# Kernel optimization log

Hardware: AMD Instinct MI355X
Metric: run time of the kernel (lower is better)

## Reference

```python
"""Hybrid diffusion / flow-matching backbone: DEPTH layers over latent tokens with an un-noised context prefix.

Inputs:
  x      (BATCH, SEQ, D_MODEL)      noisy latent tokens (flattened grid, row = t // GRID_W, col = t % GRID_W)
  c      (BATCH, D_MODEL)           per-sample conditioning vector (timestep + pooled condition)
  ctx    (BATCH, CTX_LEN, D_MODEL)  context tokens (no grid, no positions)
  c_ctx  (D_MODEL,)                 learned constant modulation vector for context tokens
  plus per-layer parameters stacked over layers.
Output: latent stream (BATCH, SEQ, D_MODEL).

Even layers: windowed GQA with sink logits + 2-D axial rotary (latent queries also read all context keys)
  in parallel with a short gated depthwise convolution, one combined in-projection, one out-projection.
Odd layers: multi-scale centred pooling mixer in parallel with grouped 2-D Fourier mixing.
Every layer: sandwich RMSNorm + adaLN shift/scale/gate, followed by a gated ConvFFN.
"""
import jax, jax.numpy as jnp
from jax import lax

D_MODEL = 1024
BATCH = 8
SEQ = 2048
DEPTH = 4

GRID_W = 64
CTX_LEN = 256
EPS = 1e-6
N_Q_HEADS = 8
N_KV_HEADS = 2
HEAD_DIM = 64
WINDOW = 128
BLOCK = 128
ROPE_BASE = 10000.0
SCONV_DIM = 512
SCONV_WIDTH = 3
POOL_DIM = 512
N_POOL_GROUPS = 4
POOL_GROUP = POOL_DIM // N_POOL_GROUPS
POOL_WINDOWS = (2, 4, 8, 16)
FFT_DIM = 512
N_FFT_GROUPS = 4
FFT_GROUP = FFT_DIM // N_FFT_GROUPS
D_FF = 2816
FFN_CONV_WIDTH = 3

Q_DIM = N_Q_HEADS * HEAD_DIM
KV_DIM = N_KV_HEADS * HEAD_DIM
ATT_IN = Q_DIM + 2 * KV_DIM + 3 * SCONV_DIM
EVEN_SPLITS = (Q_DIM, Q_DIM + KV_DIM, Q_DIM + 2 * KV_DIM, Q_DIM + 2 * KV_DIM + SCONV_DIM, Q_DIM + 2 * KV_DIM + 2 * SCONV_DIM)
MIX_OUT_EVEN = Q_DIM + SCONV_DIM
MIX_IN_ODD = POOL_DIM + FFT_DIM
N_EVEN = (DEPTH + 1) // 2
N_ODD = DEPTH // 2


def rmsnorm(x, g):
    xf = x.astype(jnp.float32)
    y = xf * lax.rsqrt(jnp.mean(xf * xf, axis=-1, keepdims=True) + EPS)
    return (y * g.astype(jnp.float32)).astype(x.dtype)


def dwconv_centred(u, w):
    k = w.shape[0]
    half = k // 2
    t = u.shape[1]
    up = jnp.pad(u, ((0, 0), (half, k - 1 - half), (0, 0)))
    return sum(up[:, j:j + t] * w[j] for j in range(k))


def _rotate(x, ang):
    f = ang.shape[-1]
    cos = jnp.cos(ang)[:, None, :].astype(x.dtype)
    sin = jnp.sin(ang)[:, None, :].astype(x.dtype)
    x1, x2 = x[..., :f], x[..., f:]
    return jnp.concatenate([x1 * cos - x2 * sin, x2 * cos + x1 * sin], axis=-1)


def rope_2d(x, row, col):
    half = HEAD_DIM // 2
    nf = half // 2
    inv = ROPE_BASE ** (-jnp.arange(nf, dtype=jnp.float32) / nf)
    ang_r = row.astype(jnp.float32)[:, None] * inv
    ang_c = col.astype(jnp.float32)[:, None] * inv
    return jnp.concatenate([_rotate(x[..., :half], ang_r), _rotate(x[..., half:], ang_c)], axis=-1)


def sink_softmax(logits, sink_b):
    m = jnp.maximum(jnp.max(logits, axis=-1, keepdims=True), sink_b)
    e = jnp.exp(logits - m)
    return e / (jnp.sum(e, axis=-1, keepdims=True) + jnp.exp(sink_b - m))


def window_attention(q, k, v, kc, vc, sink):
    b, s = q.shape[:2]
    nb = s // BLOCK
    g = N_Q_HEADS // N_KV_HEADS
    scale = HEAD_DIM ** -0.5
    qb = q.reshape(b, nb, BLOCK, N_KV_HEADS, g, HEAD_DIM)

    def band(t):
        tp = jnp.pad(t, ((0, 0), (BLOCK, BLOCK), (0, 0), (0, 0))).reshape(b, nb + 2, BLOCK, N_KV_HEADS, HEAD_DIM)
        return jnp.concatenate([tp[:, :-2], tp[:, 1:-1], tp[:, 2:]], axis=2)

    kb, vb = band(k), band(v)
    s_win = jnp.einsum('bnqhgd,bnkhd->bnhgqk', qb, kb).astype(jnp.float32) * scale
    qpos = jnp.arange(nb)[:, None] * BLOCK + jnp.arange(BLOCK)[None, :]
    kpos = jnp.arange(nb)[:, None] * BLOCK - BLOCK + jnp.arange(3 * BLOCK)[None, :]
    valid = (jnp.abs(qpos[:, :, None] - kpos[:, None, :]) <= WINDOW) & (kpos[:, None, :] >= 0) & (kpos[:, None, :] < s)
    s_win = jnp.where(valid[None, :, None, None, :, :], s_win, -jnp.inf)
    s_ctx = jnp.einsum('bnqhgd,blhd->bnhgql', qb, kc).astype(jnp.float32) * scale
    sink_b = sink.astype(jnp.float32).reshape(1, 1, N_KV_HEADS, g, 1, 1)
    p = sink_softmax(jnp.concatenate([s_win, s_ctx], axis=-1), sink_b).astype(v.dtype)
    o = (jnp.einsum('bnhgqk,bnkhd->bnqhgd', p[..., :3 * BLOCK], vb)
         + jnp.einsum('bnhgql,blhd->bnqhgd', p[..., 3 * BLOCK:], vc))
    return o.reshape(b, s, Q_DIM)


def context_attention(q, k, v, sink):
    b, l = q.shape[:2]
    g = N_Q_HEADS // N_KV_HEADS
    qg = q.reshape(b, l, N_KV_HEADS, g, HEAD_DIM)
    s = jnp.einsum('blhgd,bmhd->bhglm', qg, k).astype(jnp.float32) * (HEAD_DIM ** -0.5)
    sink_b = sink.astype(jnp.float32).reshape(1, N_KV_HEADS, g, 1, 1)
    p = sink_softmax(s, sink_b).astype(v.dtype)
    o = jnp.einsum('bhglm,bmhd->blhgd', p, v)
    return o.reshape(b, l, Q_DIM)


def even_mixer(hx, hc, w_in, sink, conv_w, w_out, row, col, ctx_out):
    b, s = hx.shape[:2]
    l = hc.shape[1]
    qx, kx, vx, bx, cx, zx = jnp.split(hx @ w_in, EVEN_SPLITS, axis=-1)
    qx = rope_2d(qx.reshape(b, s, N_Q_HEADS, HEAD_DIM), row, col)
    kx = rope_2d(kx.reshape(b, s, N_KV_HEADS, HEAD_DIM), row, col)
    vx = vx.reshape(b, s, N_KV_HEADS, HEAD_DIM)
    if ctx_out:
        qc, kc, vc, bc, cc, zc = jnp.split(hc @ w_in, EVEN_SPLITS, axis=-1)
    else:
        kc, vc = jnp.split(hc @ w_in[:, Q_DIM:Q_DIM + 2 * KV_DIM], 2, axis=-1)
    kc = kc.reshape(b, l, N_KV_HEADS, HEAD_DIM)
    vc = vc.reshape(b, l, N_KV_HEADS, HEAD_DIM)
    ax = window_attention(qx, kx, vx, kc, vc, sink)
    sx = bx * dwconv_centred(cx * zx, conv_w)
    yx = jnp.concatenate([ax, sx], axis=-1) @ w_out
    if not ctx_out:
        return yx, None
    ac = context_attention(qc.reshape(b, l, N_Q_HEADS, HEAD_DIM), kc, vc, sink)
    s_c = bc * dwconv_centred(cc * zc, conv_w)
    yc = jnp.concatenate([ac, s_c], axis=-1) @ w_out
    return yx, yc


def pool_mix(u, w_grp, scale):
    b, t = u.shape[:2]
    uf = u.astype(jnp.float32)
    cs = jnp.pad(jnp.cumsum(uf, axis=1), ((0, 0), (1, 0), (0, 0)))
    pos = jnp.arange(t)
    outs = []
    for gi, w in enumerate(POOL_WINDOWS):
        lo = jnp.clip(pos - w // 2, 0, t)
        hi = jnp.clip(pos + w - w // 2, 0, t)
        sl = slice(gi * POOL_GROUP, (gi + 1) * POOL_GROUP)
        seg = cs[:, :, sl]
        mean = (seg[:, hi] - seg[:, lo]) / (hi - lo).astype(jnp.float32)[:, None]
        outs.append(mean - uf[:, :, sl])
    p = jnp.stack(outs, axis=2).astype(u.dtype)
    y = jnp.einsum('btgc,gcd->btgd', p, w_grp).reshape(b, t, POOL_DIM)
    return y * scale


def fourier_mix(u):
    b, t = u.shape[:2]
    ug = u.astype(jnp.float32).reshape(b, t, N_FFT_GROUPS, FFT_GROUP)
    f = jnp.fft.fftn(ug, axes=(1, 3), norm='ortho').real
    return f.reshape(b, t, FFT_DIM).astype(u.dtype)


def odd_mixer(h, w_in, w_grp, scale, w_out):
    u = h @ w_in
    y = jnp.concatenate([pool_mix(u[..., :POOL_DIM], w_grp, scale), fourier_mix(u[..., POOL_DIM:])], axis=-1)
    return y @ w_out


def conv_ffn(h, w_up, conv_w, w_down):
    gate, val = jnp.split(h @ w_up, 2, axis=-1)
    return (jax.nn.silu(dwconv_centred(gate, conv_w)) * val) @ w_down


def setup_inputs(seed: int = 0) -> dict:
    key = jax.random.key(seed)
    ks = jax.random.split(key, 18)

    def nrm(k, shape, s):
        return jax.random.normal(k, shape, jnp.float32) * s

    return {
        'x': nrm(ks[0], (BATCH, SEQ, D_MODEL), 1.0),
        'c': nrm(ks[1], (BATCH, D_MODEL), 1.0),
        'ctx': nrm(ks[2], (BATCH, CTX_LEN, D_MODEL), 1.0),
        'c_ctx': nrm(ks[3], (D_MODEL,), 1.0),
        'mod_w': nrm(ks[4], (DEPTH, D_MODEL, 6 * D_MODEL), 0.5 * D_MODEL ** -0.5),
        'mod_b': nrm(ks[5], (DEPTH, 6 * D_MODEL), 0.01),
        'norm_g': 1.0 + nrm(ks[6], (DEPTH, 4, D_MODEL), 0.05),
        'att_w_in': nrm(ks[7], (N_EVEN, D_MODEL, ATT_IN), D_MODEL ** -0.5),
        'att_sink': nrm(ks[8], (N_EVEN, N_Q_HEADS), 0.5),
        'sconv_w': nrm(ks[9], (N_EVEN, SCONV_WIDTH, SCONV_DIM), SCONV_WIDTH ** -0.5),
        'att_w_out': nrm(ks[10], (N_EVEN, MIX_OUT_EVEN, D_MODEL), MIX_OUT_EVEN ** -0.5),
        'mix_w_in': nrm(ks[11], (N_ODD, D_MODEL, MIX_IN_ODD), D_MODEL ** -0.5),
        'pool_w_grp': nrm(ks[12], (N_ODD, N_POOL_GROUPS, POOL_GROUP, POOL_GROUP), POOL_GROUP ** -0.5),
        'pool_scale': 1.0 + nrm(ks[13], (N_ODD, POOL_DIM), 0.1),
        'mix_w_out': nrm(ks[14], (N_ODD, MIX_IN_ODD, D_MODEL), MIX_IN_ODD ** -0.5),
        'ffn_w_up': nrm(ks[15], (DEPTH, D_MODEL, 2 * D_FF), D_MODEL ** -0.5),
        'ffn_conv': nrm(ks[16], (DEPTH, FFN_CONV_WIDTH, D_FF), FFN_CONV_WIDTH ** -0.5),
        'ffn_w_down': nrm(ks[17], (DEPTH, D_FF, D_MODEL), D_FF ** -0.5),
    }


def reference(x, c, ctx, c_ctx, mod_w, mod_b, norm_g, att_w_in, att_sink, sconv_w, att_w_out,
              mix_w_in, pool_w_grp, pool_scale, mix_w_out, ffn_w_up, ffn_conv, ffn_w_down):
    s = x.shape[1]
    rows = s // GRID_W
    row = jnp.repeat(jnp.arange(rows), GRID_W)
    col = jnp.tile(jnp.arange(GRID_W), rows)
    silu_c = jax.nn.silu(c)
    silu_cc = jax.nn.silu(c_ctx)
    hctx = ctx
    for i in range(DEPTH):
        even = i % 2 == 0
        ctx_live = any(j % 2 == 0 for j in range(i + 1, DEPTH))
        gains = norm_g[i]
        mod_x = (silu_c @ mod_w[i] + mod_b[i])[:, None, :]
        sh1, sc1, g1, sh2, sc2, g2 = jnp.split(mod_x, 6, axis=-1)
        hx = rmsnorm(x, gains[0]) * (1.0 + sc1) + sh1
        if even or ctx_live:
            mod_c = silu_cc @ mod_w[i] + mod_b[i]
            csh1, csc1, cg1, csh2, csc2, cg2 = jnp.split(mod_c, 6, axis=-1)
            hc = rmsnorm(hctx, gains[0]) * (1.0 + csc1) + csh1
        if even:
            e = i // 2
            yx, yc = even_mixer(hx, hc, att_w_in[e], att_sink[e], sconv_w[e], att_w_out[e], row, col, ctx_live)
        else:
            o = i // 2
            yx = odd_mixer(hx, mix_w_in[o], pool_w_grp[o], pool_scale[o], mix_w_out[o])
            yc = odd_mixer(hc, mix_w_in[o], pool_w_grp[o], pool_scale[o], mix_w_out[o]) if ctx_live else None
        x = x + g1 * rmsnorm(yx, gains[1])
        hx2 = rmsnorm(x, gains[2]) * (1.0 + sc2) + sh2
        x = x + g2 * rmsnorm(conv_ffn(hx2, ffn_w_up[i], ffn_conv[i], ffn_w_down[i]), gains[3])
        if ctx_live:
            hctx = hctx + cg1 * rmsnorm(yc, gains[1])
            hc2 = rmsnorm(hctx, gains[2]) * (1.0 + csc2) + csh2
            hctx = hctx + cg2 * rmsnorm(conv_ffn(hc2, ffn_w_up[i], ffn_conv[i], ffn_w_down[i]), gains[3])
    return x
```

## Files before the change

### kernel.hip

```cpp
#include <hip/hip_runtime.h>
#include <cstdio>
#include <cstdint>

#ifndef MK_PER_PHASE
#define MK_PER_PHASE 0
#endif

#ifndef PROBE_CLASS
#define PROBE_CLASS 0
#endif
#define PROBE_REPS 3
#define GAS __attribute__((address_space(1)))
#define LAS __attribute__((address_space(3)))
typedef unsigned short bf16_t;
typedef short bf16x8 __attribute__((ext_vector_type(8)));
typedef float f32x4 __attribute__((ext_vector_type(4)));
typedef float f32x16 __attribute__((ext_vector_type(16)));
typedef unsigned u32x4 __attribute__((ext_vector_type(4)));
typedef unsigned u32x2 __attribute__((ext_vector_type(2)));
typedef GAS unsigned gu32;
#define RLX_AGENT __ATOMIC_RELAXED, __HIP_MEMORY_SCOPE_AGENT
#define LDS_WAIT() asm volatile("s_waitcnt lgkmcnt(0)" ::: "memory")
#define VM_WAIT() asm volatile("s_waitcnt vmcnt(0)" ::: "memory")

// ... 245 lines not shown
    const int fr = lane & 15, fq = lane >> 4;
    const Job& J = C.j0;
    if (u.slice >= 0) epi_slab(acc, J, u, wr, wc, fr, fq);
    else if (J.kind == K_PLAIN) epi_plain(acc, J, J.row0 + u.pm * BM, J.col0 + u.pn * BM, wr, wc, fr, fq);
    else if (J.kind == K_DFT) epi_plain(acc, J, J.row0 + ((u.pn >> 1) * J.p0 + u.pm) * BM, J.col0 + (u.pn & 1) * BM, wr, wc, fr, fq);
    else if (J.kind == K_ROPE) epi_rope(acc, J, J.row0 + u.pm * BM, J.col0 + u.pn * BM, wr, wc, fr, fq);
    else if (J.kind == K_VT) epi_vt(acc, J, u.pm, u.pn, wr, wc, fr, fq);
    else epi_ffn(acc, J, J.row0 + u.pm * BM, u.pn, wr, wc, fr, fq, lane);
}

__device__ __forceinline__ void gemm_phase(LAS unsigned char* lds, const Call& C, const int tid) {
    const int wid = __builtin_amdgcn_readfirstlane(tid >> 6), lane = tid & 63, wr = wid >> 2, wc = wid & 3, fr = lane & 15, fq = lane >> 4;
    unsigned voffA[2], voffB[2];
#pragma unroll
    for (int i = 0; i < 2; ++i) { int R, Cc; stage_rc(tid * 16 + i * 8192, R, Cc); const int Rb = (R & ~31) + perm32(R & 31);
        voffA[i] = (unsigned)(R * C.lda + Cc) * 2u; voffB[i] = (unsigned)(Rb * C.ldb + Cc) * 2u; }
    const size_t kstep = (size_t)(BK * 2);
    const size_t hstepA = (size_t)HALF * C.lda * 2, hstepB = (size_t)HALF * C.ldb * 2;
    const unsigned ldsw = (unsigned)wid * 1024u;
    const int aoff = lds_byte(wr * 64 + fr, fq * 8), boff = lds_byte(wc * 32 + fr, fq * 8);
#define PG8_SA(b, h) (((b) * 2 + (h)) * HTB)
#define PG8_SB(b, h) ((4 + (b) * 2 + (h)) * HTB)
#define PG8_STAGE(bufoff, gbase, voff) do { _Pragma("unroll") for (int _i = 0; _i < 2; ++_i) { unsigned _vo = (voff)[_i]; asm volatile("" : "+v"(_vo));   \
        __builtin_amdgcn_global_load_lds((const unsigned*)((const char*)(gbase) + _vo), (LAS unsigned*)(lds + (bufoff) + ldsw + _i * 8192), 16, 0, 0); } } while (0)
#define PG8_LDA(dst, b, h) do { _Pragma("unroll") for (int m = 0; m < 4; ++m) _Pragma("unroll") for (int k = 0; k < 2; ++k) dst[m][k] = *(const LAS bf16x8*)(lds + PG8_SA(b, h) + aoff + m * 2048 + k * 1024); } while (0)
#define PG8_LDB(dst, b, h) do { _Pragma("unroll") for (int n = 0; n < 2; ++n) _Pragma("unroll") for (int k = 0; k < 2; ++k) dst[n][k] = *(const LAS bf16x8*)(lds + PG8_SB(b, h) + boff + n * 2048 + k * 1024); } while (0)
#define PG8_MMA(ai, bj, At, Bt) do { __builtin_amdgcn_s_setprio(1); _Pragma("unroll") for (int m = 0; m < 4; ++m) _Pragma("unroll") for (int n = 0; n < 2; ++n) _Pragma("unroll") for (int k = 0; k < 2; ++k) \
        acc[ai][bj][m][n] = __builtin_amdgcn_mfma_f32_16x16x32_bf16(Bt[n][k], At[m][k], acc[ai][bj][m][n], 0, 0, 0); __builtin_amdgcn_s_setprio(0); } while (0)
#define PG8_WAIT_V(n) asm volatile("s_waitcnt vmcnt(" #n ")" ::: "memory")
#define PG8_WAIT_L(n) asm volatile("s_waitcnt lgkmcnt(" #n ")" ::: "memory")
#define PG8_BAR __builtin_amdgcn_s_barrier()
#define PG8_SCHED __builtin_amdgcn_sched_barrier(0)
#define PG8_APTR(u) ((const char*)C.j0.A + (size_t)(u).pm * 2 * hstepA + (size_t)(u).kp0 * (4 * BK))
#define PG8_BPTR(u) ((const char*)C.j0.B + (size_t)(u).pn * 2 * hstepB + (size_t)(u).kp0 * (4 * BK))
    Unit cur, nxt; int ui = 0;
    next_unit(C, 0, cur.pm, cur.pn, cur.kp0, cur.np, cur.slice);
    if (cur.pm < 0) return;
    f32x4 acc[2][2][4][2];
#pragma unroll
    for (int a = 0; a < 2; ++a)
#pragma unroll
        for (int b = 0; b < 2; ++b)
#pragma unroll
            for (int m = 0; m < 4; ++m)
#pragma unroll
                for (int n = 0; n < 2; ++n) acc[a][b][m][n] = (f32x4){0.f, 0.f, 0.f, 0.f};
    bf16x8 At[4][2], B0[2][2], B1[2][2];
    const char* cA = PG8_APTR(cur); const char* cB = PG8_BPTR(cur);
    PG8_STAGE(PG8_SB(0, 0), cB, voffB); PG8_STAGE(PG8_SB(0, 1), cB + hstepB, voffB); PG8_STAGE(PG8_SA(0, 0), cA, voffA); PG8_STAGE(PG8_SA(0, 1), cA + hstepA, voffA);
    if (wr == 1) PG8_BAR;
    PG8_WAIT_V(2); PG8_BAR;
    PG8_STAGE(PG8_SB(1, 0), cB + kstep, voffB); PG8_STAGE(PG8_SA(1, 0), cA + kstep, voffA); PG8_STAGE(PG8_SB(1, 1), cB + hstepB + kstep, voffB);
    PG8_WAIT_V(6); PG8_BAR;
    for (;;) {
        next_unit(C, ui + 1, nxt.pm, nxt.pn, nxt.kp0, nxt.np, nxt.slice);
        const bool has_next = nxt.pm >= 0;
        const char* nA = has_next ? PG8_APTR(nxt) : cA; const char* nB = has_next ? PG8_BPTR(nxt) : cB;
        const int nt = 2 * cur.np;
        for (int t = 0; t < nt; t += 2) {
            const bool last = (t == nt - 2);
            const char* a1 = cA + (size_t)(t + 1) * kstep;
            const char* a2 = last ? nA : cA + (size_t)(t + 2) * kstep; const char* b2 = last ? nB : cB + (size_t)(t + 2) * kstep;
            const char* a3 = a2 + kstep; const char* b3 = b2 + kstep;
            PG8_LDB(B0, 0, 0); PG8_LDB(B1, 0, 1); PG8_SCHED; PG8_LDA(At, 0, 0); PG8_STAGE(PG8_SA(1, 1), a1 + hstepA, voffA);
            PG8_WAIT_V(8); PG8_WAIT_L(0); PG8_BAR; PG8_MMA(0, 0, At, B0); PG8_MMA(0, 1, At, B1); PG8_BAR; PG8_SCHED;
            PG8_LDA(At, 0, 1); PG8_STAGE(PG8_SB(0, 0), b2, voffB); PG8_STAGE(PG8_SB(0, 1), b2 + hstepB, voffB); PG8_STAGE(PG8_SA(0, 0), a2, voffA);
            PG8_WAIT_V(8); PG8_WAIT_L(0); PG8_BAR; PG8_MMA(1, 0, At, B0); PG8_MMA(1, 1, At, B1); PG8_BAR; PG8_SCHED;
            PG8_LDB(B0, 1, 0); PG8_LDB(B1, 1, 1); PG8_SCHED; PG8_LDA(At, 1, 0); PG8_STAGE(PG8_SA(0, 1), a2 + hstepA, voffA);
            PG8_WAIT_V(8); PG8_WAIT_L(0); PG8_BAR; PG8_MMA(0, 0, At, B0); PG8_MMA(0, 1, At, B1); PG8_BAR; PG8_SCHED;
            PG8_LDA(At, 1, 1); PG8_STAGE(PG8_SB(1, 0), b3, voffB); PG8_STAGE(PG8_SB(1, 1), b3 + hstepB, voffB); PG8_STAGE(PG8_SA(1, 0), a3, voffA);
            PG8_WAIT_V(8); PG8_WAIT_L(0); PG8_BAR; PG8_MMA(1, 0, At, B0); PG8_MMA(1, 1, At, B1); PG8_BAR; PG8_SCHED;
        }
        if (wr == 0) PG8_BAR;
        epilogue(acc, C, cur, wr, wc, fr, fq, lane);
        if (!has_next) break;
#pragma unroll
        for (int a = 0; a < 2; ++a)
#pragma unroll
            for (int b = 0; b < 2; ++b)
#pragma unroll
                for (int m = 0; m < 4; ++m)
#pragma unroll
                    for (int n = 0; n < 2; ++n) acc[a][b][m][n] = (f32x4){0.f, 0.f, 0.f, 0.f};
        cur.pm = nxt.pm; cur.pn = nxt.pn; cur.kp0 = nxt.kp0; cur.np = nxt.np; cur.slice = nxt.slice; cA = nA; cB = nB; ++ui;
        if (wr == 1) PG8_BAR;
    }
    PG8_WAIT_V(0);
    PG8_BAR;
#undef PG8_SA
#undef PG8_SB
#undef PG8_STAGE
#undef PG8_LDA
#undef PG8_LDB
#undef PG8_MMA
#undef PG8_WAIT_V
#undef PG8_WAIT_L
#undef PG8_BAR
#undef PG8_SCHED
#undef PG8_APTR
#undef PG8_BPTR
}
}

__device__ __forceinline__ void tr_item(const float* src, int ldn, bf16_t* dst, bf16_t* dst2, int ldk, LAS float* scr, int lane) {
    f32x4 v[8]; const int r8 = lane >> 3, c4 = lane & 7;
#pragma unroll
    for (int i = 0; i < 8; ++i) v[i] = *(const f32x4*)(src + (size_t)(8 * i + r8) * ldn + 4 * c4);
#pragma unroll
    for (int i = 0; i < 8; ++i) { LAS float* w = scr + (8 * i + r8) * 33 + 4 * c4; w[0] = v[i][0]; w[1] = v[i][1]; w[2] = v[i][2]; w[3] = v[i][3]; }
    LDS_WAIT(); asm volatile("" ::: "memory");
    const int c = lane & 7;
#pragma unroll
    for (int j = 0; j < 4; ++j) { const int n = (lane >> 3) + 8 * j; const LAS float* sp = scr + (8 * c) * 33 + n;
        u32x4 o; o.x = cvt_pk_bf16(sp[0 * 33], sp[1 * 33]); o.y = cvt_pk_bf16(sp[2 * 33], sp[3 * 33]); o.z = cvt_pk_bf16(sp[4 * 33], sp[5 * 33]); o.w = cvt_pk_bf16(sp[6 * 33], sp[7 * 33]);
        *(u32x4*)(dst + (size_t)n * ldk + 8 * c) = o; if (dst2) *(u32x4*)(dst2 + (size_t)n * ldk + 8 * c) = o; }
    LDS_WAIT(); asm volatile("" ::: "memory");
}

struct Args { const float* in[18]; float* out; unsigned char* ws; int ph_lo, ph_hi, dry, pad; };

__device__ __forceinline__ void mod_item(LAS unsigned char* lds, const Args& a, int item, int tid) {
    const int l = item >> 6, n0 = 96 * (item & 63);
    const float* cv = a.in[1]; const float* cc = a.in[3]; const float* mw = a.in[4] + (size_t)l * DM * 6144; const float* mb = a.in[5] + l * 6144;
    LAS float* sv = (LAS float*)lds; LAS float* red = (LAS float*)(lds + 40960);
    for (int i = tid; i < 9 * DM; i += NTHR) { const int r = i >> 10, k = i & 1023; const float v = r < 8 ? cv[r * DM + k] : cc[k]; sv[i] = v / (1.0f + __expf(-v)); }
    __syncthreads();
    const int col4 = tid % 24, kg = tid / 24;
    if (kg < 21) {
        f32x4 acc[9];
#pragma unroll
        for (int r = 0; r < 9; ++r) acc[r] = (f32x4){0.f, 0.f, 0.f, 0.f};
#pragma unroll 7
        for (int k = kg; k < DM; k += 21) {
            const f32x4 w = *(const f32x4*)(mw + (size_t)k * 6144 + n0 + 4 * col4);
#pragma unroll
            for (int r = 0; r < 9; ++r) acc[r] += w * sv[r * DM + k];
        }
#pragma unroll
        for (int r = 0; r < 9; ++r)
#pragma unroll
            for (int e = 0; e < 4; ++e) red[(kg * 9 + r) * 96 + 4 * col4 + e] = acc[r][e];
    }
    __syncthreads();
    float* modx = (float*)(a.ws + WS_MODX); float* modc = (float*)(a.ws + WS_MODC);
    for (int idx = tid; idx < 9 * 96; idx += NTHR) {
        const int r = idx / 96, n = idx % 96; float s = mb[n0 + n];
        for (int g = 0; g < 21; ++g) s += red[(g * 9 + r) * 96 + n];
        if (r < 8) modx[((size_t)(l * 8 + r)) * 6144 + n0 + n] = s; else modc[(size_t)l * 6144 + n0 + n] = s;
    }
    __syncthreads();
}

__device__ __forceinline__ void fold_in_item(LAS unsigned char* lds, const Args& a, int item, int tid) {
    const int o = item >> 8, g = (item >> 6) & 3, kc = item & 63;
    const float* W = a.in[11] + (size_t)o * DM * DM; bf16_t* WMI = (bf16_t*)(a.ws + WS_WMI + o * SZ_WMI);
    LAS float* Wl = (LAS float*)lds; const LAS float* tab = (const LAS float*)(lds + LDS_COSTAB);
    LAS float* tc = (LAS float*)(lds + 8192); LAS float* ts = tc + 128;
    if (tid < 128) { tc[tid] = tab[16 * tid]; ts[tid] = tab[(16 * tid - 512) & 2047]; }
#pragma unroll
    for (int i = 0; i < 4; ++i) { const int idx = tid + NTHR * i, kk = idx >> 7, j = idx & 127; Wl[idx] = W[(size_t)(16 * kc + kk) * DM + 512 + 128 * g + j]; }
    __syncthreads();
    const int jp = tid & 127, kq = tid >> 7;
    float ac[4] = {0.f, 0.f, 0.f, 0.f}, as[4] = {0.f, 0.f, 0.f, 0.f};
#pragma unroll 4
    for (int j = 0; j < 128; ++j) {
        const int ph = (j * jp) & 127; const float cvv = tc[ph], svv = ts[ph];
#pragma unroll
        for (int q = 0; q < 4; ++q) { const float w = Wl[(4 * kq + q) * 128 + j]; ac[q] += w * cvv; as[q] += w * svv; }
    }
    u32x2 oc, os; oc.x = cvt_pk_bf16(ac[0], ac[1]); oc.y = cvt_pk_bf16(ac[2], ac[3]); os.x = cvt_pk_bf16(as[0], as[1]); os.y = cvt_pk_bf16(as[2], as[3]);
    *(u32x2*)(WMI + (size_t)(512 + 128 * g + jp) * DM + 16 * kc + 4 * kq) = oc;
    *(u32x2*)(WMI + (size_t)(1024 + 128 * g + jp) * DM + 16 * kc + 4 * kq) = os;
    __syncthreads();
}
__device__ __forceinline__ void fold_out_item(LAS unsigned char* lds, const Args& a, int item, int tid) {
    const int o = item >> 7, g = (item >> 5) & 3, nc = item & 31;
    const float* WG = a.in[12] + (size_t)(o * 4 + g) * 128 * 128; const float* SC = a.in[13] + o * 512 + 128 * g; const float* WO = a.in[14] + (size_t)o * DM * DM + (size_t)(128 * g) * DM + 32 * nc;
    bf16_t* WMO = (bf16_t*)(a.ws + WS_WMO + o * SZ_WMO);
    LAS float* Wg = (LAS float*)lds; LAS float* Wo = (LAS float*)(lds + 66560);
    {
        f32x4 t[8];
#pragma unroll
        for (int i = 0; i < 8; ++i) t[i] = *(const f32x4*)(WG + 4 * (tid + NTHR * i));
        float wo[8];
#pragma unroll
        for (int i = 0; i < 8; ++i) { const int idx = tid + NTHR * i, d = idx >> 5, nn = idx & 31; wo[i] = SC[d] * WO[(size_t)d * DM + nn]; }
#pragma unroll
        for (int i = 0; i < 8; ++i) { const int idx = 4 * (tid + NTHR * i), c = idx >> 7, d = idx & 127; LAS float* w = Wg + c * 129 + d; w[0] = t[i][0]; w[1] = t[i][1]; w[2] = t[i][2]; w[3] = t[i][3]; }
#pragma unroll
        for (int i = 0; i < 8; ++i) Wo[tid + NTHR * i] = wo[i];
    }
    __syncthreads();
    const int c = tid & 127, nq = tid >> 7;
    float acc[8];
#pragma unroll
    for (int e = 0; e < 8; ++e) acc[e] = 0.f;
    for (int d = 0; d < 128; ++d) { const float wg = Wg[c * 129 + d];
#pragma unroll
        for (int e = 0; e < 8; ++e) acc[e] += wg * Wo[d * 32 + 8 * nq + e]; }
#pragma unroll
    for (int e = 0; e < 8; ++e) WMO[(size_t)(32 * nc + 8 * nq + e) * KMO + 128 * g + c] = (bf16_t)(cvt_pk_bf16(acc[e], 0.f) & 0xffffu);
    __syncthreads();
}

__device__ __forceinline__ void tr_layer(LAS unsigned char* lds, const Args& a, int l, int wr, int nw, int lane, int wave) {
    LAS float* scr = (LAS float*)(lds + wave * 8448);
    constexpr int I_WIN = 16 * 72, I_WOUT = 16 * 32, I_WMI = 16 * 16, I_WMO = 8 * 32, I_WUP = 16 * 176, I_WDN = 44 * 32;
    const bool even = (l & 1) == 0; const int eo = l >> 1;
    const int n1 = even ? I_WIN : I_WMI, n2 = even ? I_WOUT : I_WMO, NIT = n1 + n2 + I_WUP + I_WDN;
    for (int it = wr; it < NIT; it += nw) {
        int r = it;
        if (r < n1) {
            if (even) { const int kb = r / 72, nb = r % 72;
                tr_item(a.in[7] + (size_t)eo * DM * ATT_IN + (size_t)(64 * kb) * ATT_IN + 32 * nb, ATT_IN, (bf16_t*)(a.ws + WS_WIN + eo * SZ_WIN) + (size_t)(32 * nb) * DM + 64 * kb, nullptr, DM, scr, lane); }
            else { const int kb = r / 16, nb = r % 16;
                tr_item(a.in[11] + (size_t)eo * DM * DM + (size_t)(64 * kb) * DM + 32 * nb, DM, (bf16_t*)(a.ws + WS_WMI + eo * SZ_WMI) + (size_t)(32 * nb) * DM + 64 * kb, nullptr, DM, scr, lane); }
            continue; }
        r -= n1;
        if (r < n2) {
            const int kb = r / 32, nb = r % 32;
            if (even) tr_item(a.in[10] + (size_t)eo * DM * DM + (size_t)(64 * kb) * DM + 32 * nb, DM, (bf16_t*)(a.ws + WS_WOUT + eo * SZ_WOUT) + (size_t)(32 * nb) * DM + 64 * kb, nullptr, DM, scr, lane);
            else { bf16_t* d1 = (bf16_t*)(a.ws + WS_WMO + eo * SZ_WMO) + (size_t)(32 * nb) * KMO + 512 + 64 * kb;
                tr_item(a.in[14] + (size_t)eo * DM * DM + (size_t)(512 + 64 * kb) * DM + 32 * nb, DM, d1, d1 + 512, KMO, scr, lane); }
            continue; }
        r -= n2;
        if (r < I_WUP) { const int kb = r / 176, nb = r % 176, j = nb >> 3, sub = nb & 7;
            const int scol = sub < 4 ? 128 * j + 32 * sub : DFF + 128 * j + 32 * (sub - 4);
            tr_item(a.in[15] + (size_t)l * DM * NUP + (size_t)(64 * kb) * NUP + scol, NUP, (bf16_t*)(a.ws + WS_WUP + l * SZ_WUP) + (size_t)(32 * nb) * DM + 64 * kb, nullptr, DM, scr, lane); continue; }
        r -= I_WUP;
        { const int kb = r / 32, nb = r % 32;
            tr_item(a.in[17] + (size_t)l * DFF * DM + (size_t)(64 * kb) * DM + 32 * nb, DM, (bf16_t*)(a.ws + WS_WDN + l * SZ_WDN) + (size_t)(32 * nb) * DFF + 64 * kb, nullptr, DFF, scr, lane); }
    }
}
__device__ __forceinline__ void fold_layer(LAS unsigned char* lds, const Args& a, int o, int rk, int n, int tid) {
    { LAS float* tab = (LAS float*)(lds + LDS_COSTAB); for (int i = tid; i < 2048; i += NTHR) tab[i] = cospif((float)i * (1.0f / 1024.0f)); }
    __syncthreads();
    for (int it = rk; it < 256; it += n) fold_in_item(lds, a, o * 256 + it, tid);
    for (int it = rk; it < 128; it += n) fold_out_item(lds, a, o * 128 + it, tid);
    if (o == 0) {
        const LAS float* tab = (const LAS float*)(lds + LDS_COSTAB);
        const int gt = rk * NTHR + tid, NT = n * NTHR;
        bf16_t* FM = (bf16_t*)(a.ws + WS_FMAT);
        for (int idx = gt; idx < 2048 * 512; idx += NT) {
            const int k = idx >> 9, ch = idx & 511, s = ch >> 8, t0 = (ch & 255) * 8; float v[8];
#pragma unroll
            for (int e = 0; e < 8; ++e) { const int ph = (k * (t0 + e)) & 2047; v[e] = s ? -tab[(ph - 512) & 2047] * (1.0f / 512.0f) : tab[ph] * (1.0f / 512.0f); }
            u32x4 w; w.x = cvt_pk_bf16(v[0], v[1]); w.y = cvt_pk_bf16(v[2], v[3]); w.z = cvt_pk_bf16(v[4], v[5]); w.w = cvt_pk_bf16(v[6], v[7]);
            *(u32x4*)(FM + (size_t)k * 4096 + ch * 8) = w;
        }
        bf16_t* FC = (bf16_t*)(a.ws + WS_FC); const float nc = 0.005524271728019903f;
        for (int idx = gt; idx < 256 * 64; idx += NT) {
            const int k = idx >> 6, ch = idx & 63, s = ch >> 5, t0 = (ch & 31) * 8; float v[8];
#pragma unroll
            for (int e = 0; e < 8; ++e) { const int ph = ((k * (t0 + e)) & 255) * 8; v[e] = s ? -tab[(ph - 512) & 2047] * nc : tab[ph] * nc; }
            u32x4 w; w.x = cvt_pk_bf16(v[0], v[1]); w.y = cvt_pk_bf16(v[2], v[3]); w.z = cvt_pk_bf16(v[4], v[5]); w.w = cvt_pk_bf16(v[6], v[7]);
            *(u32x4*)(FC + (size_t)k * 512 + ch * 8) = w;
        }
    }
    __syncthreads();
}
__device__ __forceinline__ void prologue_a(LAS unsigned char* lds, const Args& a, int tid, int lane, int wave, int G) {
    const int bx = blockIdx.x;
    for (int it = bx; it < 256; it += G) mod_item(lds, a, it, tid);
    tr_layer(lds, a, 0, bx * NWAVES + wave, G * NWAVES, lane, wave);
    { const int gt = bx * NTHR + tid, NT = G * NTHR; float* TC = (float*)(a.ws + WS_TAB); float* TS = TC + 1024;
      for (int idx = gt; idx < 1024; idx += NT) { const int pos = idx >> 4, j = idx & 15; const float inv = powf(10000.0f, -(float)j / 16.0f); const float ang = (float)pos * inv; TC[idx] = cosf(ang); TS[idx] = sinf(ang); } }
    __syncthreads();
}

__device__ __forceinline__ void ld_row_f32(const float* p, int lane, f32x4 (&v)[4]) {
#pragma unroll
    for (int j = 0; j < 4; ++j) v[j] = *(const f32x4*)(p + 4 * lane + 256 * j);
}
__device__ __forceinline__ float row_rs(const f32x4 (&v)[4]) {
    float s = 0.f;
#pragma unroll
    for (int j = 0; j < 4; ++j) s += (v[j][0] * v[j][0] + v[j][1] * v[j][1]) + (v[j][2] * v[j][2] + v[j][3] * v[j][3]);
    return __builtin_amdgcn_rsqf(wave_sum(s) * (1.0f / DM) + EPS);
}
__device__ __forceinline__ void norm_mod_store(const f32x4 (&x)[4], const float* gain, const float* sc, const float* sh, bf16_t* hrow, int lane) {
    const float rs = row_rs(x);
#pragma unroll
    for (int j = 0; j < 4; ++j) {
        const int c = 4 * lane + 256 * j;
        const f32x4 g = *(const f32x4*)(gain + c), s1 = *(const f32x4*)(sc + c), s0 = *(const f32x4*)(sh + c);
        const f32x4 h = (x[j] * rs * g) * (s1 + 1.0f) + s0;
        u32x2 w; w.x = cvt_pk_bf16(h[0], h[1]); w.y = cvt_pk_bf16(h[2], h[3]);
        *(u32x2*)(hrow + c) = w;
    }
}
typedef GAS const float* gcf;
struct RowRegs { f32x4 x[4], y[4], gt[4], sc[4], sh[4]; };
struct RowCtx { gcf xsX, xsC, modx, modc, slab; GAS const bf16_t* Y; int layer, which, ns, lane; bool do_norm; };
__device__ __forceinline__ void row_load(RowRegs& R, const RowCtx& c, int row) {
    const bool isx = row < MX; const int b = row >> 11, lane = c.lane;
    gcf xi = isx ? c.xsX + (size_t)row * DM : c.xsC + (size_t)(row - MX) * DM;
#pragma unroll
    for (int j = 0; j < 4; ++j) R.x[j] = *(const GAS f32x4*)(xi + 4 * lane + 256 * j);
    gcf mod = isx ? c.modx + (size_t)(c.layer * 8 + b) * 6144 : c.modc + (size_t)c.layer * 6144;
    gcf modn = (c.which == 2) ? mod + (isx ? 8 * 6144 : 6144) : mod;
    const int so = c.which == 1 ? 4096 : 1024, ho = c.which == 1 ? 3072 : 0;
    if (c.do_norm) {
#pragma unroll
        for (int j = 0; j < 4; ++j) { R.sc[j] = *(const GAS f32x4*)(modn + so + 4 * lane + 256 * j); R.sh[j] = *(const GAS f32x4*)(modn + ho + 4 * lane + 256 * j); }
    }
    if (c.which != 0) {
        gcf gate = mod + (c.which == 1 ? 2048 : 5120);
#pragma unroll
        for (int j = 0; j < 4; ++j) R.gt[j] = *(const GAS f32x4*)(gate + 4 * lane + 256 * j);
        if (isx) {
#pragma unroll
            for (int j = 0; j < 4; ++j) { const u32x2 w = *(const GAS u32x2*)(c.Y + (size_t)row * DM + 4 * lane + 256 * j); R.y[j] = (f32x4){bf_lo(w.x), bf_hi(w.x), bf_lo(w.y), bf_hi(w.y)}; }
        } else {
            gcf sl = c.slab + (size_t)(row - MX) * DM;
#pragma unroll
            for (int j = 0; j < 4; ++j) R.y[j] = *(const GAS f32x4*)(sl + 4 * lane + 256 * j);
            for (int k = 1; k < c.ns; ++k)
#pragma unroll
                for (int j = 0; j < 4; ++j) R.y[j] += *(const GAS f32x4*)(sl + (size_t)k * MC * DM + 4 * lane + 256 * j);
        }
    }
}
__device__ __forceinline__ void row_finish(RowRegs& R, const RowCtx& c, int row, const f32x4 (&gA)[4], const f32x4 (&gB)[4], GAS float* xo, GAS bf16_t* ho) {
    const int lane = c.lane;
    if (c.which != 0) {
        const float rsy = row_rs(R.y);
#pragma unroll
        for (int j = 0; j < 4; ++j) { R.x[j] = R.x[j] + R.gt[j] * (R.y[j] * rsy * gA[j]); *(GAS f32x4*)(xo + 4 * lane + 256 * j) = R.x[j]; }
    }
    if (c.do_norm) {
        const float rs = row_rs(R.x);
#pragma unroll
        for (int j = 0; j < 4; ++j) {
            const f32x4 h = (R.x[j] * rs * gB[j]) * (R.sc[j] + 1.0f) + R.sh[j];
            u32x2 w; w.x = cvt_pk_bf16(h[0], h[1]); w.y = cvt_pk_bf16(h[2], h[3]);
            *(GAS u32x2*)(ho + 4 * lane + 256 * j) = w;
        }
    }
}
__device__ __forceinline__ void row_phase(const Args& a, int layer, int which, int nrows, int lane, int gw, int NGW) {
    RowCtx c; c.layer = layer; c.which = which; c.lane = lane; c.do_norm = !(which == 2 && layer == DEPTH - 1);
    c.modx = (gcf)(a.ws + WS_MODX); c.modc = (gcf)(a.ws + WS_MODC); c.Y = (GAS const bf16_t*)(a.ws + WS_Y);
    c.slab = (gcf)(a.ws + (which == 1 ? WS_BIG : WS_MIX)); c.ns = which == 1 ? SL_OUT : SL_DN;
    GAS float* hctx = (GAS float*)(a.ws + WS_HCTX); GAS float* xoX = a.dry ? (GAS float*)(a.ws + WS_BIG) : (GAS float*)a.out; GAS bf16_t* HX = (GAS bf16_t*)(a.ws + WS_HX);
    const bool first = layer == 0 && which < 2;
    c.xsX = first ? (gcf)a.in[0] : (gcf)a.out; c.xsC = first ? (gcf)a.in[2] : (gcf)hctx;
    gcf gains = (gcf)a.in[6];
    f32x4 gA[4], gB[4];
    { gcf pa = gains + (layer * 4 + (which == 1 ? 1 : 3)) * DM; gcf pb = gains + ((which == 2 ? layer + 1 : layer) * 4 + (which == 1 ? 2 : 0)) * DM;
      if (!c.do_norm) pb = pa;
#pragma unroll
      for (int j = 0; j < 4; ++j) { gA[j] = *(const GAS f32x4*)(pa + 4 * lane + 256 * j); gB[j] = *(const GAS f32x4*)(pb + 4 * lane + 256 * j); } }
    const int nX = (MX + NGW - 1) / NGW, nC = nrows > MX ? (nrows - MX + NGW - 1) / NGW : 0;
    for (int i = 0; i < nX + nC; i += 2) {
        int rowA = i < nX ? gw * nX + i : MX + gw * nC + (i - nX); const int lim = i < nX ? MX : nrows;
        int rowB = i + 1 < nX ? gw * nX + i + 1 : MX + gw * nC + (i + 1 - nX); const int limB = i + 1 < nX ? MX : nrows;
        const bool okA = rowA < lim, two = okA && (i + 1 < nX + nC) && rowB < limB;
        if (!okA) { if (i + 1 < nX + nC && rowB < limB) { rowA = rowB; } else continue; }
        if (!two) rowB = rowA;
        RowRegs A, B;
        row_load(A, c, rowA); row_load(B, c, rowB);
        row_finish(A, c, rowA, gA, gB, rowA < MX ? xoX + (size_t)rowA * DM : hctx + (size_t)(rowA - MX) * DM, HX + (size_t)rowA * DM);
        if (two) row_finish(B, c, rowB, gA, gB, rowB < MX ? xoX + (size_t)rowB * DM : hctx + (size_t)(rowB - MX) * DM, HX + (size_t)rowB * DM);
    }
}

typedef short v4i16_t __attribute__((ext_vector_type(4)));
constexpr int AT_KP = 144, AT_VP = 192;
constexpr int AT_KB = 128 * AT_KP, AT_VB = 128 * AT_VP, AT_BUF = AT_KB + AT_VB, AT_STG = 2 * AT_BUF, AT_STGW = 32 * 144, AT_SCR = AT_STG + 8 * AT_STGW;
static_assert(AT_SCR + 8 * 256 <= RING_BYTES, "attention LDS map");
constexpr float AT_THR = 8.0f;
__device__ __forceinline__ int crow(int r, int hi) { return (r & 3) + 8 * (r >> 2) + 4 * hi; }

__device__ __forceinline__ void attn_unit(LAS unsigned char* lds, const bf16_t* U, bf16_t* MIXo, const float* sink8, int b, int hk, int qrow0, int qpos0, bool latent, int tid) {
    const int lane = tid & 63, r32 = lane & 31, hi = lane >> 5, wid = __builtin_amdgcn_readfirstlane(tid >> 6);
    const int hq = 4 * hk + (wid >> 1), rowoff = 32 * (wid & 1), qa = qpos0 + rowoff;
    const int ctxrow0 = MX + b * CTXL, nst = latent ? 5 : 2;
    bf16x8 qf[4];
#pragma unroll
    for (int d0 = 0; d0 < 4; ++d0) qf[d0] = *(const bf16x8*)(U + (size_t)(qrow0 + rowoff + r32) * ATT_IN + hq * 64 + 16 * d0 + 8 * hi);
    const float sink2 = sink8[hq] * LOG2E;
    float mref = sink2, lsum = hi == 0 ? 1.f : 0.f;
    f32x16 o0, o1, negm;
#pragma unroll
    for (int r = 0; r < 16; ++r) { o0[r] = 0.f; o1[r] = 0.f; negm[r] = -sink2; }
    volatile LAS float* scr = (volatile LAS float*)(lds + AT_SCR) + wid * 64;
    const int skey = tid >> 3, sch = tid & 7;
    u32x4 kr0, kr1, vr0, vr1;
#define AT_ROW(st, key) ((st) < 2 ? ctxrow0 + 128 * (st) + (key) : b * SEQ + min(max(qpos0 - 128 + 128 * ((st) - 2) + (key), 0), SEQ - 1))
#define AT_LOAD(st) do { const bf16_t* p0_ = U + (size_t)AT_ROW(st, skey) * ATT_IN + 512 + hk * 64 + 8 * sch; const bf16_t* p1_ = U + (size_t)AT_ROW(st, skey + 64) * ATT_IN + 512 + hk * 64 + 8 * sch; \
        kr0 = *(const u32x4*)p0_; vr0 = *(const u32x4*)(p0_ + 128); kr1 = *(const u32x4*)p1_; vr1 = *(const u32x4*)(p1_ + 128); } while (0)
// ... 292 lines not shown
```

Measured before the change: 2.679 ms.

## Use fp32 MFMA for Fourier and pooling weight folding with larger work items

The weight-folding prologue that merges the Fourier DFT into the odd-layer in-projection, and the grouped pooling weights into the out-projection, now runs on 32x32x2 fp32 MFMA instructions instead of scalar FMA loops. Work items grow to 64-row or 64-column tiles, so there are fewer items and fewer barrier cycles. Global loads are vectorised and staged into padded LDS tiles to avoid bank conflicts. The rounding order of the fp32 accumulation changes slightly, and fewer items may leave some blocks idle during this phase.

```diff
diff --git a/kernel.hip b/kernel.hip
--- a/kernel.hip
+++ b/kernel.hip
@@ -421,54 +421,61 @@
 }
 
 __device__ __forceinline__ void fold_in_item(LAS unsigned char* lds, const Args& a, int item, int tid) {
-    const int o = item >> 8, g = (item >> 6) & 3, kc = item & 63;
+    const int o = item >> 6, g = (item >> 4) & 3, kc = item & 15;
     const float* W = a.in[11] + (size_t)o * DM * DM; bf16_t* WMI = (bf16_t*)(a.ws + WS_WMI + o * SZ_WMI);
     LAS float* Wl = (LAS float*)lds; const LAS float* tab = (const LAS float*)(lds + LDS_COSTAB);
-    LAS float* tc = (LAS float*)(lds + 8192); LAS float* ts = tc + 128;
+    LAS float* tc = (LAS float*)(lds + 64 * 129 * 4); LAS float* ts = tc + 128;
     if (tid < 128) { tc[tid] = tab[16 * tid]; ts[tid] = tab[(16 * tid - 512) & 2047]; }
-#pragma unroll
-    for (int i = 0; i < 4; ++i) { const int idx = tid + NTHR * i, kk = idx >> 7, j = idx & 127; Wl[idx] = W[(size_t)(16 * kc + kk) * DM + 512 + 128 * g + j]; }
-    __syncthreads();
-    const int jp = tid & 127, kq = tid >> 7;
-    float ac[4] = {0.f, 0.f, 0.f, 0.f}, as[4] = {0.f, 0.f, 0.f, 0.f};
-#pragma unroll 4
-    for (int j = 0; j < 128; ++j) {
-        const int ph = (j * jp) & 127; const float cvv = tc[ph], svv = ts[ph];
-#pragma unroll
-        for (int q = 0; q < 4; ++q) { const float w = Wl[(4 * kq + q) * 128 + j]; ac[q] += w * cvv; as[q] += w * svv; }
-    }
-    u32x2 oc, os; oc.x = cvt_pk_bf16(ac[0], ac[1]); oc.y = cvt_pk_bf16(ac[2], ac[3]); os.x = cvt_pk_bf16(as[0], as[1]); os.y = cvt_pk_bf16(as[2], as[3]);
-    *(u32x2*)(WMI + (size_t)(512 + 128 * g + jp) * DM + 16 * kc + 4 * kq) = oc;
-    *(u32x2*)(WMI + (size_t)(1024 + 128 * g + jp) * DM + 16 * kc + 4 * kq) = os;
+    {   f32x4 t[4];
+#pragma unroll
+        for (int i = 0; i < 4; ++i) { const int idx = tid + NTHR * i, kk = idx >> 5, j4 = idx & 31; t[i] = *(const f32x4*)(W + (size_t)(64 * kc + kk) * DM + 512 + 128 * g + 4 * j4); }
+#pragma unroll
+        for (int i = 0; i < 4; ++i) { const int idx = tid + NTHR * i, kk = idx >> 5, j4 = idx & 31; LAS float* w = Wl + kk * 129 + 4 * j4; w[0] = t[i][0]; w[1] = t[i][1]; w[2] = t[i][2]; w[3] = t[i][3]; } }
+    __syncthreads();
+    const int lane = tid & 63, wv = tid >> 6, i32 = lane & 31, hi = lane >> 5, kh = wv >> 2, jb = wv & 3, jp = 32 * jb + i32;
+    f32x16 dc, ds;
+#pragma unroll
+    for (int r = 0; r < 16; ++r) { dc[r] = 0.f; ds[r] = 0.f; }
+    const LAS float* arow = Wl + (32 * kh + i32) * 129 + hi;
+#pragma unroll 8
+    for (int st = 0; st < 64; ++st) {
+        const float av = arow[2 * st]; const int ph = ((2 * st + hi) * jp) & 127;
+        dc = __builtin_amdgcn_mfma_f32_32x32x2f32(av, tc[ph], dc, 0, 0, 0);
+        ds = __builtin_amdgcn_mfma_f32_32x32x2f32(av, ts[ph], ds, 0, 0, 0);
+    }
+    bf16_t* oc = WMI + (size_t)(512 + 128 * g + jp) * DM + 64 * kc + 32 * kh + 4 * hi; bf16_t* os = oc + (size_t)512 * DM;
+#pragma unroll
+    for (int q = 0; q < 4; ++q) {
+        u32x2 wc, ws_; wc.x = cvt_pk_bf16(dc[4 * q], dc[4 * q + 1]); wc.y = cvt_pk_bf16(dc[4 * q + 2], dc[4 * q + 3]); ws_.x = cvt_pk_bf16(ds[4 * q], ds[4 * q + 1]); ws_.y = cvt_pk_bf16(ds[4 * q + 2], ds[4 * q + 3]);
+        *(u32x2*)(oc + 8 * q) = wc; *(u32x2*)(os + 8 * q) = ws_;
+    }
     __syncthreads();
 }
 __device__ __forceinline__ void fold_out_item(LAS unsigned char* lds, const Args& a, int item, int tid) {
-    const int o = item >> 7, g = (item >> 5) & 3, nc = item & 31;
-    const float* WG = a.in[12] + (size_t)(o * 4 + g) * 128 * 128; const float* SC = a.in[13] + o * 512 + 128 * g; const float* WO = a.in[14] + (size_t)o * DM * DM + (size_t)(128 * g) * DM + 32 * nc;
+    const int o = item >> 6, g = (item >> 4) & 3, nc = item & 15;
+    const float* WG = a.in[12] + (size_t)(o * 4 + g) * 128 * 128; const float* SC = a.in[13] + o * 512 + 128 * g; const float* WO = a.in[14] + (size_t)o * DM * DM + (size_t)(128 * g) * DM + 64 * nc;
     bf16_t* WMO = (bf16_t*)(a.ws + WS_WMO + o * SZ_WMO);
     LAS float* Wg = (LAS float*)lds; LAS float* Wo = (LAS float*)(lds + 66560);
-    {
-        f32x4 t[8];
+    {   f32x4 t[8], u[4];
 #pragma unroll
         for (int i = 0; i < 8; ++i) t[i] = *(const f32x4*)(WG + 4 * (tid + NTHR * i));
-        float wo[8];
-#pragma unroll
-        for (int i = 0; i < 8; ++i) { const int idx = tid + NTHR * i, d = idx >> 5, nn = idx & 31; wo[i] = SC[d] * WO[(size_t)d * DM + nn]; }
+#pragma unroll
+        for (int i = 0; i < 4; ++i) { const int idx = tid + NTHR * i, d = idx >> 4, n4 = idx & 15; u[i] = *(const f32x4*)(WO + (size_t)d * DM + 4 * n4) * SC[d]; }
 #pragma unroll
         for (int i = 0; i < 8; ++i) { const int idx = 4 * (tid + NTHR * i), c = idx >> 7, d = idx & 127; LAS float* w = Wg + c * 129 + d; w[0] = t[i][0]; w[1] = t[i][1]; w[2] = t[i][2]; w[3] = t[i][3]; }
 #pragma unroll
-        for (int i = 0; i < 8; ++i) Wo[tid + NTHR * i] = wo[i];
-    }
-    __syncthreads();
-    const int c = tid & 127, nq = tid >> 7;
-    float acc[8];
-#pragma unroll
-    for (int e = 0; e < 8; ++e) acc[e] = 0.f;
-    for (int d = 0; d < 128; ++d) { const float wg = Wg[c * 129 + d];
-#pragma unroll
-        for (int e = 0; e < 8; ++e) acc[e] += wg * Wo[d * 32 + 8 * nq + e]; }
-#pragma unroll
-    for (int e = 0; e < 8; ++e) WMO[(size_t)(32 * nc + 8 * nq + e) * KMO + 128 * g + c] = (bf16_t)(cvt_pk_bf16(acc[e], 0.f) & 0xffffu);
+        for (int i = 0; i < 4; ++i) { const int idx = tid + NTHR * i, d = idx >> 4, n4 = idx & 15; LAS float* w = Wo + d * 65 + 4 * n4; w[0] = u[i][0]; w[1] = u[i][1]; w[2] = u[i][2]; w[3] = u[i][3]; } }
+    __syncthreads();
+    const int lane = tid & 63, wv = tid >> 6, i32 = lane & 31, hi = lane >> 5, cb = wv & 3, nb = wv >> 2;
+    f32x16 dd;
+#pragma unroll
+    for (int r = 0; r < 16; ++r) dd[r] = 0.f;
+    const LAS float* arow = Wg + (32 * cb + i32) * 129 + hi; const LAS float* bcol = Wo + hi * 65 + 32 * nb + i32;
+#pragma unroll 8
+    for (int st = 0; st < 64; ++st) dd = __builtin_amdgcn_mfma_f32_32x32x2f32(arow[2 * st], bcol[2 * st * 65], dd, 0, 0, 0);
+    bf16_t* op = WMO + (size_t)(64 * nc + 32 * nb + i32) * KMO + 128 * g + 32 * cb + 4 * hi;
+#pragma unroll
+    for (int q = 0; q < 4; ++q) { u32x2 w; w.x = cvt_pk_bf16(dd[4 * q], dd[4 * q + 1]); w.y = cvt_pk_bf16(dd[4 * q + 2], dd[4 * q + 3]); *(u32x2*)(op + 8 * q) = w; }
     __syncthreads();
 }
 
@@ -504,8 +511,8 @@
 __device__ __forceinline__ void fold_layer(LAS unsigned char* lds, const Args& a, int o, int rk, int n, int tid) {
     { LAS float* tab = (LAS float*)(lds + LDS_COSTAB); for (int i = tid; i < 2048; i += NTHR) tab[i] = cospif((float)i * (1.0f / 1024.0f)); }
     __syncthreads();
-    for (int it = rk; it < 256; it += n) fold_in_item(lds, a, o * 256 + it, tid);
-    for (int it = rk; it < 128; it += n) fold_out_item(lds, a, o * 128 + it, tid);
+    for (int it = rk; it < 64; it += n) fold_in_item(lds, a, o * 64 + it, tid);
+    for (int it = rk; it < 64; it += n) fold_out_item(lds, a, o * 64 + (it + 64) % 64, tid);
     if (o == 0) {
         const LAS float* tab = (const LAS float*)(lds + LDS_COSTAB);
         const int gt = rk * NTHR + tid, NT = n * NTHR;
```

Result: no change. 2.637 ms (-1.6%).
